# Optimization experiments

Hardware: AMD Instinct MI355X
Metric: run time of the kernel (lower is better)

The kernel has to match this reference:

```python
"""Hybrid decoder trunk: DEPTH layers with Hymba-style parallel head groups.

Each layer:
  xn = RMSNorm(h)
  one combined input projection xn @ w_in, columns partitioned into
    [q | k | v | forget logits]  -> forgetting-attention head group (8 heads x 128)
    [u | v]                      -> chunked causal spatial-gating MLP head group (4 heads x 128)
    [pool channels]              -> multi-scale causal pooling head group (4 groups x 128)
  concat(head-group outputs) @ w_out added to the residual
  h += SwiGLU(RMSNorm(h))
  h += (p[i] @ w_ple_proj) * sigmoid(RMSNorm(h) @ w_ple_gate)   (per-layer input embedding)

Inputs:  x (BATCH, SEQ, D_MODEL), p (DEPTH, BATCH, SEQ, 256), per-layer weights stacked on a leading DEPTH axis.
Output:  (BATCH, SEQ, D_MODEL)
"""
import jax, jax.numpy as jnp
from jax import lax

D_MODEL = 2048
BATCH = 4
SEQ = 2048
DEPTH = 4

D_MIX = D_MODEL
HEAD_DIM = 128
ATTN_WIDTH = D_MIX // 2
N_ATTN_HEADS = ATTN_WIDTH // HEAD_DIM
GMLP_WIDTH = D_MIX // 4
N_GMLP_HEADS = 4
GMLP_HEAD_DIM = GMLP_WIDTH // N_GMLP_HEADS
POOL_WIDTH = D_MIX - ATTN_WIDTH - GMLP_WIDTH
N_POOL_GROUPS = 4
POOL_GROUP_DIM = POOL_WIDTH // N_POOL_GROUPS
POOL_WINDOWS = (2, 4, 8, 16)
CHUNK = 128
Q_BLOCK = 128
D_PLE = 256
D_FF = -(-8 * D_MODEL // (3 * 256)) * 256
EPS = 1e-6

D_PROJ = 3 * ATTN_WIDTH + N_ATTN_HEADS + 2 * GMLP_WIDTH + POOL_WIDTH
SPLIT_POINTS = (
    ATTN_WIDTH,
    2 * ATTN_WIDTH,
    3 * ATTN_WIDTH,
    3 * ATTN_WIDTH + N_ATTN_HEADS,
    3 * ATTN_WIDTH + N_ATTN_HEADS + GMLP_WIDTH,
    3 * ATTN_WIDTH + N_ATTN_HEADS + 2 * GMLP_WIDTH,
)


def rms_norm(x, gain):
    xf = x.astype(jnp.float32)
    y = xf * lax.rsqrt(jnp.mean(xf * xf, axis=-1, keepdims=True) + EPS)
    return (y * gain.astype(jnp.float32)).astype(x.dtype)


def fox_attention(q, k, v, log_f):
    """Forgetting attention. q,k,v: (B,S,H,Dh); log_f: (B,S,H) float32.
    logit[t,s] = q_t.k_s / sqrt(Dh) + sum_{s<j<=t} log f_j, causal. Returns (B,S,H*Dh)."""
    B, S, H, Dh = q.shape
    nb = S // Q_BLOCK
    c = jnp.cumsum(log_f, axis=1)
    q_blocks = q.reshape(B, nb, Q_BLOCK, H, Dh).transpose(1, 0, 3, 2, 4)
    cq_blocks = c.reshape(B, nb, Q_BLOCK, H).transpose(1, 0, 3, 2)
    pos_blocks = jnp.arange(S, dtype=jnp.int32).reshape(nb, Q_BLOCK)
    kh = k.transpose(0, 2, 1, 3)
    vh = v.transpose(0, 2, 1, 3)
    ck = c.transpose(0, 2, 1)
    kpos = jnp.arange(S, dtype=jnp.int32)
    scale = Dh ** -0.5

    def one_block(args):
        q_blk, cq_blk, qpos = args
        s = jnp.einsum('bhqd,bhkd->bhqk', q_blk, kh, preferred_element_type=jnp.float32) * scale
        s = s + (cq_blk[..., :, None] - ck[:, :, None, :])
        s = jnp.where(qpos[:, None] >= kpos[None, :], s, -jnp.inf)
        w = jax.nn.softmax(s, axis=-1)
        return jnp.einsum('bhqk,bhkd->bhqd', w.astype(vh.dtype), vh)

    out = lax.map(one_block, (q_blocks, cq_blocks, pos_blocks))
    return out.transpose(1, 0, 3, 2, 4).reshape(B, S, H * Dh)


def gmlp_mixer(u, v, v_gain, w_s, b_s):
    """Chunked causal spatial gating: u * (W_s v + b) within 128-position chunks.
    u,v: (B,S,GMLP_WIDTH); v_gain: (G,Dg); w_s: (G,CHUNK,CHUNK); b_s: (G,CHUNK)."""
    B, S, _ = u.shape
    nc = S // CHUNK
    u = jax.nn.gelu(u)
    v = jax.nn.gelu(v).reshape(B, S, N_GMLP_HEADS, GMLP_HEAD_DIM)
    v = rms_norm(v, v_gain).reshape(B, nc, CHUNK, N_GMLP_HEADS, GMLP_HEAD_DIM)
    w = w_s * jnp.tril(jnp.ones((CHUNK, CHUNK), w_s.dtype))[None]
    mixed = jnp.einsum('gts,bnsgc->bntgc', w, v) + b_s.T[None, None, :, :, None]
    return u * mixed.reshape(B, S, GMLP_WIDTH)


def pool_mixer(xp, w_pool, scale):
    """Multi-scale causal pooling: per channel group g, trailing mean over POOL_WINDOWS[g]
    positions minus the token, then per-group linear map and per-channel scale.
    xp: (B,S,POOL_WIDTH); w_pool: (G,Dp,Dp); scale: (POOL_WIDTH,)."""
    B, S, _ = xp.shape
    x4 = xp.reshape(B, S, N_POOL_GROUPS, POOL_GROUP_DIM)
    cs = jnp.cumsum(x4.astype(jnp.float32), axis=1)
    cpad = jnp.concatenate([jnp.zeros((B, 1, N_POOL_GROUPS, POOL_GROUP_DIM), jnp.float32), cs], axis=1)
    t = jnp.arange(S, dtype=jnp.int32)[:, None]
    win = jnp.asarray(POOL_WINDOWS, dtype=jnp.int32)[None, :]
    lo = jnp.maximum(t + 1 - win, 0)
    cnt = (t + 1 - lo).astype(jnp.float32)
    g_idx = jnp.arange(N_POOL_GROUPS, dtype=jnp.int32)[None, :]
    window_sum = cs - cpad[:, lo, g_idx, :]
    d = (window_sum / cnt[None, :, :, None] - x4.astype(jnp.float32)).astype(xp.dtype)
    y = jnp.einsum('bsgc,gcd->bsgd', d, w_pool)
    return y.reshape(B, S, POOL_WIDTH) * scale


def setup_inputs(seed: int = 0) -> dict:
    key = jax.random.key(seed)
    ks = jax.random.split(key, 20)
    f32 = jnp.float32

    def nrm(k, shape, s):
        return jax.random.normal(k, shape, f32) * s

    def gain(k, shape):
        return 1.0 + 0.05 * jax.random.normal(k, shape, f32)

    return {
        "x": jax.random.normal(ks[0], (BATCH, SEQ, D_MODEL), f32),
        "p": jax.random.normal(ks[1], (DEPTH, BATCH, SEQ, D_PLE), f32),
        "norm_mix": gain(ks[2], (DEPTH, D_MODEL)),
        "w_in": nrm(ks[3], (DEPTH, D_MODEL, D_PROJ), D_MODEL ** -0.5),
        "q_norm": gain(ks[4], (DEPTH, HEAD_DIM)),
        "k_norm": gain(ks[5], (DEPTH, HEAD_DIM)),
        "forget_bias": 3.0 + 0.5 * jax.random.normal(ks[6], (DEPTH, N_ATTN_HEADS), f32),
        "gmlp_v_norm": gain(ks[7], (DEPTH, N_GMLP_HEADS, GMLP_HEAD_DIM)),
        "gmlp_w_s": nrm(ks[8], (DEPTH, N_GMLP_HEADS, CHUNK, CHUNK), CHUNK ** -0.5),
        "gmlp_b_s": 1.0 + 0.1 * jax.random.normal(ks[9], (DEPTH, N_GMLP_HEADS, CHUNK), f32),
        "pool_w": nrm(ks[10], (DEPTH, N_POOL_GROUPS, POOL_GROUP_DIM, POOL_GROUP_DIM), POOL_GROUP_DIM ** -0.5),
        "pool_scale": 1.0 + 0.1 * jax.random.normal(ks[11], (DEPTH, POOL_WIDTH), f32),
        "w_out": nrm(ks[12], (DEPTH, D_MIX, D_MODEL), D_MIX ** -0.5),
        "norm_ffn": gain(ks[13], (DEPTH, D_MODEL)),
        "w_ffn_gate": nrm(ks[14], (DEPTH, D_MODEL, D_FF), D_MODEL ** -0.5),
        "w_ffn_up": nrm(ks[15], (DEPTH, D_MODEL, D_FF), D_MODEL ** -0.5),
        "w_ffn_down": nrm(ks[16], (DEPTH, D_FF, D_MODEL), D_FF ** -0.5),
        "norm_ple": gain(ks[17], (DEPTH, D_MODEL)),
        "w_ple_gate": nrm(ks[18], (DEPTH, D_MODEL, D_MODEL), D_MODEL ** -0.5),
        "w_ple_proj": nrm(ks[19], (DEPTH, D_PLE, D_MODEL), D_PLE ** -0.5),
    }


def reference(x, p, norm_mix, w_in, q_norm, k_norm, forget_bias, gmlp_v_norm, gmlp_w_s, gmlp_b_s,
              pool_w, pool_scale, w_out, norm_ffn, w_ffn_gate, w_ffn_up, w_ffn_down,
              norm_ple, w_ple_gate, w_ple_proj):
    B, S, _ = x.shape
    h = x
    for i in range(DEPTH):
        xn = rms_norm(h, norm_mix[i])
        proj = xn @ w_in[i]
        q, k, v, f_logit, gu, gv, xp = jnp.split(proj, SPLIT_POINTS, axis=-1)
        q = rms_norm(q.reshape(B, S, N_ATTN_HEADS, HEAD_DIM), q_norm[i])
        k = rms_norm(k.reshape(B, S, N_ATTN_HEADS, HEAD_DIM), k_norm[i])
        v = v.reshape(B, S, N_ATTN_HEADS, HEAD_DIM)
        log_f = jax.nn.log_sigmoid((f_logit + forget_bias[i]).astype(jnp.float32))
        y_attn = fox_attention(q, k, v, log_f)
        y_gmlp = gmlp_mixer(gu, gv, gmlp_v_norm[i], gmlp_w_s[i], gmlp_b_s[i])
        y_pool = pool_mixer(xp, pool_w[i], pool_scale[i])
        mix = jnp.concatenate([y_attn, y_gmlp, y_pool], axis=-1)
        h = h + mix @ w_out[i]
        xn = rms_norm(h, norm_ffn[i])
        h = h + (jax.nn.silu(xn @ w_ffn_gate[i]) * (xn @ w_ffn_up[i])) @ w_ffn_down[i]
        gate = jax.nn.sigmoid(rms_norm(h, norm_ple[i]) @ w_ple_gate[i])
        h = h + (p[i] @ w_ple_proj[i]) * gate
    return h
```

## Files before the change

kernel.hip:

```cpp
#include <hip/hip_runtime.h>
#include <hip/hip_cooperative_groups.h>
#include <cstdio>
#include <cstdint>
namespace cg = cooperative_groups;
#ifndef REP_PRO
#define REP_PRO 1
#define REP_A 1
#define REP_C 1
#define REP_ATT 1
#define REP_F 1
#define REP_N 1
#define REP_SYNC 1
#endif
namespace pg8 {
#define PG8_LAS __attribute__((address_space(3)))
typedef unsigned short bf16_t;
typedef short bf16x8 __attribute__((ext_vector_type(8)));
typedef float f32x4 __attribute__((ext_vector_type(4)));
typedef unsigned u32x4 __attribute__((ext_vector_type(4)));
constexpr int BM = 256, BK = 64, HALF = 128, HTB = HALF * BK * 2  , STAGE_BYTES = 8 * HTB, NXCD = 8, WGM = 8;

__host__ __device__ __forceinline__ int lds_byte(int r, int c) { const int st = (r >> 4) * 2 + (c >> 5), rr = r & 15, cc = c & 31, ob = rr * 64 + cc * 2; return st * 1024 + (ob ^ (((ob >> 9) & 1) << 5)); }
__host__ __device__ __forceinline__ void stage_rc(int b, int& R, int& C) { const int st = b / 1024, sb = b % 1024, swz = sb ^ (((sb >> 9) & 1) << 5); R = (st >> 1) * 16 + swz / 64; C = (st & 1) * 32 + (swz % 64) / 2; }
__host__ __device__ __forceinline__ int perm32(int rho) { const int n = rho >> 4, i = rho & 15; return 8 * (i >> 2) + 4 * n + (i & 3); }
// ... 155 lines not shown
        PG8_STAGE(PG8_SB(1, 0), cB + kstep, voffB); PG8_STAGE(PG8_SA(1, 0), cA + kstep, voffA); PG8_STAGE(PG8_SB(1, 1), cB + hstep + kstep, voffB);
        PG8_WAIT_V(6); PG8_BAR;
    } else {
        PG8_STAGE(PG8_SB(0, 0), cB, voffB); PG8_STAGE(PG8_SA(0, 0), cA, voffA); PG8_STAGE(PG8_SB(0, 1), cB + hstep, voffB); PG8_STAGE(PG8_SA(0, 1), cA + hstep, voffA);
        if (wr == 1) PG8_BAR;
        PG8_WAIT_V(4); PG8_BAR;
        PG8_STAGE(PG8_SB(1, 0), cB + kstep, voffB); PG8_STAGE(PG8_SA(1, 0), cA + kstep, voffA); PG8_STAGE(PG8_SB(1, 1), cB + hstep + kstep, voffB);
        PG8_WAIT_V(6); PG8_BAR;
    }
    for (;;) {
        const bool has_next = S.next(ui + 1, nxt);
        const char* nA = has_next ? (const char*)g.A + (size_t)nxt.pm * tstep : cA; const char* nB = has_next ? (const char*)g.Bt + (size_t)nxt.pn * tstep : cB;
        for (int t = 0; t < nt; t += 2) {
            const bool last = (t == nt - 2);
            const char* a1 = cA + (size_t)(t + 1) * kstep;
            const char* a2 = last ? nA : cA + (size_t)(t + 2) * kstep; const char* b2 = last ? nB : cB + (size_t)(t + 2) * kstep;
            const char* a3 = a2 + kstep; const char* b3 = b2 + kstep;
            if (last && has_next) S.a_ready(nxt);
            if constexpr (SP2) {
            PG8_LDB(B0, 0, 0); PG8_LDB(B1, 0, 1); PG8_SCHED; PG8_LDA(At, 0, 0); PG8_STAGE(PG8_SA(1, 1), a1 + hstep, voffA);
            PG8_WAIT_V(8); PG8_WAIT_L(0); PG8_BAR; PG8_MMA(0, 0, At, B0); PG8_MMA(0, 1, At, B1); PG8_BAR; PG8_SCHED;
            PG8_LDA(At, 0, 1); PG8_STAGE(PG8_SB(0, 0), b2, voffB); PG8_STAGE(PG8_SB(0, 1), b2 + hstep, voffB); PG8_STAGE(PG8_SA(0, 0), a2, voffA);
            PG8_WAIT_V(8); PG8_WAIT_L(0); PG8_BAR; PG8_MMA(1, 0, At, B0); PG8_MMA(1, 1, At, B1); PG8_BAR; PG8_SCHED;
            PG8_LDB(B0, 1, 0); PG8_LDB(B1, 1, 1); PG8_SCHED; PG8_LDA(At, 1, 0); PG8_STAGE(PG8_SA(0, 1), a2 + hstep, voffA);
            PG8_WAIT_V(8); PG8_WAIT_L(0); PG8_BAR; PG8_MMA(0, 0, At, B0); PG8_MMA(0, 1, At, B1); PG8_BAR; PG8_SCHED;
            PG8_LDA(At, 1, 1); PG8_STAGE(PG8_SB(1, 0), b3, voffB); PG8_STAGE(PG8_SB(1, 1), b3 + hstep, voffB); PG8_STAGE(PG8_SA(1, 0), a3, voffA);
            PG8_WAIT_V(8); PG8_WAIT_L(0); PG8_BAR; PG8_MMA(1, 0, At, B0); PG8_MMA(1, 1, At, B1); PG8_BAR; PG8_SCHED;
            } else {
            PG8_LDB(B0, 0, 0); PG8_SCHED; PG8_LDA(At, 0, 0); PG8_STAGE(PG8_SA(1, 1), a1 + hstep, voffA);
            PG8_WAIT_L(8); PG8_BAR; PG8_WAIT_L(0); PG8_MMA(0, 0, At, B0); PG8_BAR; PG8_SCHED;
            PG8_LDB(B1, 0, 1); PG8_STAGE(PG8_SB(0, 0), b2, voffB);
            PG8_BAR; PG8_WAIT_L(0); PG8_MMA(0, 1, At, B1); PG8_BAR;
            PG8_LDA(At, 0, 1); PG8_STAGE(PG8_SA(0, 0), a2, voffA);
            PG8_BAR; PG8_WAIT_L(0); PG8_MMA(1, 0, At, B0); PG8_BAR; PG8_SCHED;
            PG8_STAGE(PG8_SB(0, 1), b2 + hstep, voffB);
            PG8_WAIT_V(6); PG8_BAR; PG8_MMA(1, 1, At, B1); PG8_BAR;
            PG8_LDB(B0, 1, 0); PG8_SCHED; PG8_LDA(At, 1, 0); PG8_STAGE(PG8_SA(0, 1), a2 + hstep, voffA);
            PG8_WAIT_L(8); PG8_BAR; PG8_WAIT_L(0); PG8_MMA(0, 0, At, B0); PG8_BAR; PG8_SCHED;
            PG8_LDB(B1, 1, 1); PG8_STAGE(PG8_SB(1, 0), b3, voffB);
            PG8_BAR; PG8_WAIT_L(0); PG8_MMA(0, 1, At, B1); PG8_BAR;
            PG8_LDA(At, 1, 1); PG8_STAGE(PG8_SA(1, 0), a3, voffA);
            PG8_BAR; PG8_WAIT_L(0); PG8_MMA(1, 0, At, B0); PG8_BAR; PG8_SCHED;
            PG8_STAGE(PG8_SB(1, 1), b3 + hstep, voffB);
            PG8_WAIT_V(6); PG8_BAR; PG8_MMA(1, 1, At, B1); PG8_BAR;
            }
        }
        if constexpr (ALIGN_EPI) { if (wr == 0) PG8_BAR; }
        if constexpr (!Epi::AFTER_DRAIN) { E(acc, cur, wr, wc, fr, fq); S.done(cur); }
        if (!has_next) break;
#pragma unroll
        for (int a = 0; a < 2; ++a)
#pragma unroll
            for (int b = 0; b < 2; ++b)
#pragma unroll
                for (int m = 0; m < 4; ++m)
#pragma unroll
                    for (int n = 0; n < 2; ++n) acc[a][b][m][n] = (f32x4){0.f, 0.f, 0.f, 0.f};
        cur = nxt; cA = nA; cB = nB; ++ui;
        if constexpr (ALIGN_EPI) { if (wr == 1) PG8_BAR; }
    }
    PG8_WAIT_V(0);
    if constexpr (!ALIGN_EPI) { if (wr == 0) PG8_BAR; }
    PG8_BAR;
    if constexpr (Epi::AFTER_DRAIN) { E.fused(acc, cur, wr, wc, fr, fq, lds, wid, lane); S.done(cur); }
#undef PG8_SA
#undef PG8_SB
#undef PG8_STAGE
#undef PG8_LDA
#undef PG8_LDB
#undef PG8_MMA
#undef PG8_WAIT_V
#undef PG8_WAIT_L
#undef PG8_BAR
#undef PG8_SCHED
}
}

constexpr int M = 8192, DM = 2048, SEQ = 2048, NPROJ = 4608, DPROJ_SRC = 4616, DFF = 5632, NGU = 11264, DPLE = 256, DEPTH = 4;
constexpr size_t SZ_WIN = (size_t)NPROJ * DM * 2, SZ_WOUT = (size_t)DM * DM * 2, SZ_WGU = (size_t)NGU * DM * 2, SZ_WDN = (size_t)DM * DFF * 2, SZ_WPG = SZ_WOUT, SZ_WPP = (size_t)DM * DPLE * 2;
constexpr size_t OFF_WIN = 0, OFF_WOUT = OFF_WIN + SZ_WIN, OFF_WGU = OFF_WOUT + SZ_WOUT, OFF_WDN = OFF_WGU + SZ_WGU, OFF_WPG = OFF_WDN + SZ_WDN, OFF_WPP = OFF_WPG + SZ_WPG, SZ_LAYER = OFF_WPP + SZ_WPP;
constexpr size_t WS_W = 1u << 20, WS_XN = WS_W + DEPTH * SZ_LAYER, WS_PROJ = WS_XN + (size_t)M * DM * 2, WS_MIX = WS_PROJ + (size_t)M * NPROJ * 2, WS_ACT = WS_MIX + (size_t)M * DM * 2,
                 WS_PP = WS_ACT + (size_t)M * DFF * 2, WS_PBF = WS_PP + (size_t)M * DM * 2, WS_LOGF = WS_PBF + (size_t)DEPTH * M * DPLE * 2, WS_CUM = WS_LOGF + (size_t)M * 8 * 4, WS_END = WS_CUM + (size_t)M * 8 * 4;
constexpr int LDS_BYTES = 147456;
constexpr float EPS = 1e-6f;

typedef unsigned short bf16;
typedef unsigned v4u __attribute__((ext_vector_type(4)));
typedef unsigned v2u __attribute__((ext_vector_type(2)));
typedef float f32x4 __attribute__((ext_vector_type(4)));
#define LAS __attribute__((address_space(3)))
#define LDS_WAIT() asm volatile("s_waitcnt lgkmcnt(0)" ::: "memory")
#define OPAQUE_TID() int tid; { int t_ = threadIdx.x; asm volatile("" : "+v"(t_)); tid = t_; } const int lane = tid & 63, wave = __builtin_amdgcn_readfirstlane(tid >> 6); (void)lane; (void)wave

__device__ __forceinline__ unsigned f2bf(float f) { unsigned u = __builtin_bit_cast(unsigned, f); return (u + 0x7fffu + ((u >> 16) & 1u)) >> 16; }
__device__ __forceinline__ unsigned pk2(float lo, float hi) { return f2bf(lo) | (f2bf(hi) << 16); }
__device__ __forceinline__ float bflo(unsigned w) { return __uint_as_float(w << 16); }
__device__ __forceinline__ float bfhi(unsigned w) { return __uint_as_float(w & 0xffff0000u); }
__device__ __forceinline__ float bf2f(bf16 v) { return __uint_as_float((unsigned)v << 16); }
__device__ __forceinline__ float wave_sum(float v) {
#pragma unroll
    for (int o = 1; o < 64; o <<= 1) v += __shfl_xor(v, o);
    return v;
}
__device__ __forceinline__ float gelu_tanh(float x) { const float y2 = 1.5957691216057308f * (x + 0.044715f * x * x * x); return x / (1.0f + __expf(-y2)); }
__device__ __forceinline__ float log_sigmoid(float x) { return fminf(x, 0.f) - __logf(1.0f + __expf(-fabsf(x))); }

__device__ __forceinline__ unsigned char* opq_ptr(unsigned char* p) { asm volatile("" : "+s"(p)); return p; }
struct Args { const float* in[20]; float* out; unsigned char* ws; };
enum { I_X = 0, I_P, I_NORM_MIX, I_W_IN, I_Q_NORM, I_K_NORM, I_FBIAS, I_GV_NORM, I_G_WS, I_G_BS, I_POOL_W, I_POOL_SCALE, I_W_OUT, I_NORM_FFN, I_W_GATE, I_W_UP, I_W_DOWN, I_NORM_PLE, I_W_PG, I_W_PP };

__device__ __forceinline__ void transpose_item(const float* W, int ldw, bf16* WT, int K, int k0, LAS float* scr, int lane) {
#pragma unroll 8
    for (int i = 0; i < 32; ++i) { const int kk = 2 * i + (lane >> 5); scr[kk * 33 + (lane & 31)] = W[(size_t)(k0 + kk) * ldw + (lane & 31)]; }
    LDS_WAIT(); asm volatile("" ::: "memory");
    const int c = lane & 7;
#pragma unroll
    for (int j = 0; j < 4; ++j) { const int n = (lane >> 3) + 8 * j; const LAS float* s = scr + (8 * c) * 33 + n;
        v4u o; o.x = pk2(s[0 * 33], s[1 * 33]); o.y = pk2(s[2 * 33], s[3 * 33]); o.z = pk2(s[4 * 33], s[5 * 33]); o.w = pk2(s[6 * 33], s[7 * 33]);
        *(v4u*)(WT + (size_t)n * K + k0 + 8 * c) = o; }
    LDS_WAIT(); asm volatile("" ::: "memory");
}

__device__ __forceinline__ void prologue_weights(const Args& a, LAS unsigned char* lds) {
    OPAQUE_TID();
    LAS float* scr = (LAS float*)(lds + wave * 16384);
    const int gw = blockIdx.x * 8 + wave, NGW = gridDim.x * 8;
    constexpr int I_IN = 32 * 144, I_OUT = 32 * 64, I_GU = 32 * 352, I_DN = 88 * 64, I_PG = 32 * 64, I_PPN = 4 * 64, I_L = I_IN + I_OUT + I_GU + I_DN + I_PG + I_PPN;
    for (int it = gw; it < DEPTH * I_L; it += NGW) {
        const int L = it / I_L; int r = it - L * I_L;
        unsigned char* wl = a.ws + WS_W + (size_t)L * SZ_LAYER;
        const float* src; int ldw, K, k0; bf16* dst;
        if (r < I_IN) { const int kb = r / 144, nb = r - kb * 144, n0 = nb * 32, c0 = n0 < 3072 ? n0 : n0 + 8;
            src = a.in[I_W_IN] + (size_t)L * DM * DPROJ_SRC + c0; ldw = DPROJ_SRC; K = DM; k0 = kb * 64; dst = (bf16*)(wl + OFF_WIN) + (size_t)n0 * DM; }
        else if ((r -= I_IN) < I_OUT) { const int kb = r / 64, nb = r - kb * 64, n0 = nb * 32;
            src = a.in[I_W_OUT] + (size_t)L * DM * DM + n0; ldw = DM; K = DM; k0 = kb * 64; dst = (bf16*)(wl + OFF_WOUT) + (size_t)n0 * DM; }
        else if ((r -= I_OUT) < I_GU) { const int kb = r / 352, nb = r - kb * 352, n0 = nb * 32, t = n0 >> 8, within = n0 & 255, half = within >> 7, j0 = within & 127;
            src = (half ? a.in[I_W_UP] : a.in[I_W_GATE]) + (size_t)L * DM * DFF + t * 128 + j0; ldw = DFF; K = DM; k0 = kb * 64; dst = (bf16*)(wl + OFF_WGU) + (size_t)n0 * DM; }
        else if ((r -= I_GU) < I_DN) { const int kb = r / 64, nb = r - kb * 64, n0 = nb * 32;
            src = a.in[I_W_DOWN] + (size_t)L * DFF * DM + n0; ldw = DM; K = DFF; k0 = kb * 64; dst = (bf16*)(wl + OFF_WDN) + (size_t)n0 * DFF; }
        else if ((r -= I_DN) < I_PG) { const int kb = r / 64, nb = r - kb * 64, n0 = nb * 32;
            src = a.in[I_W_PG] + (size_t)L * DM * DM + n0; ldw = DM; K = DM; k0 = kb * 64; dst = (bf16*)(wl + OFF_WPG) + (size_t)n0 * DM; }
        else { r -= I_PG; const int kb = r / 64, nb = r - kb * 64, n0 = nb * 32;
            src = a.in[I_W_PP] + (size_t)L * DPLE * DM + n0; ldw = DM; K = DPLE; k0 = kb * 64; dst = (bf16*)(wl + OFF_WPP) + (size_t)n0 * DPLE; }
        transpose_item(src, ldw, dst, K, k0, scr, lane);
    }
    { const size_t n8 = (size_t)DEPTH * M * DPLE / 8; const float* p = a.in[I_P]; bf16* pb = (bf16*)(a.ws + WS_PBF);
      for (size_t i = (size_t)blockIdx.x * 512 + tid; i < n8; i += (size_t)gridDim.x * 512) {
          const f32x4 x0 = *(const f32x4*)(p + i * 8), x1 = *(const f32x4*)(p + i * 8 + 4);
          v4u o; o.x = pk2(x0[0], x0[1]); o.y = pk2(x0[2], x0[3]); o.z = pk2(x1[0], x1[1]); o.w = pk2(x1[2], x1[3]);
          *(v4u*)(pb + i * 8) = o; } }
}

__device__ __forceinline__ void norm_phase(const float* h, const float* gain, bf16* xn, bool with_f, const float* win_l, const float* fbias, float* logf,
                                           unsigned char* lds) {
    OPAQUE_TID();
    float* wf = (float*)lds;
    if (with_f) {
        for (int c = tid; c < DM; c += 512) {
            const f32x4 x0 = *(const f32x4*)(win_l + (size_t)c * DPROJ_SRC + 3072), x1 = *(const f32x4*)(win_l + (size_t)c * DPROJ_SRC + 3076);
            wf[0 * DM + c] = x0[0]; wf[1 * DM + c] = x0[1]; wf[2 * DM + c] = x0[2]; wf[3 * DM + c] = x0[3];
            wf[4 * DM + c] = x1[0]; wf[5 * DM + c] = x1[1]; wf[6 * DM + c] = x1[2]; wf[7 * DM + c] = x1[3]; }
        __syncthreads();
    }
    const int gw = blockIdx.x * 8 + wave, NGW = gridDim.x * 8;
    f32x4 g[8];
#pragma unroll
    for (int j = 0; j < 8; ++j) g[j] = *(const f32x4*)(gain + 4 * lane + 256 * j);
    for (int row = gw; row < M; row += NGW) {
        const f32x4* xr = (const f32x4*)(h + (size_t)row * DM) + lane;
        f32x4 v[8]; float ss = 0.f;
#pragma unroll
        for (int j = 0; j < 8; ++j) { v[j] = xr[64 * j]; ss += (v[j][0] * v[j][0] + v[j][1] * v[j][1]) + (v[j][2] * v[j][2] + v[j][3] * v[j][3]); }
        ss = wave_sum(ss);
        const float rinv = 1.0f / sqrtf(ss * (1.0f / DM) + EPS);
        v2u* o8 = (v2u*)(xn + (size_t)row * DM) + lane;
#pragma unroll
        for (int j = 0; j < 8; ++j) { v[j] = v[j] * rinv * g[j]; v2u w; w.x = pk2(v[j][0], v[j][1]); w.y = pk2(v[j][2], v[j][3]); o8[64 * j] = w; }
        if (with_f) {
            float f[8];
#pragma unroll
            for (int hh = 0; hh < 8; ++hh) { float s = 0.f;
#pragma unroll
                for (int j = 0; j < 8; ++j) { const f32x4 w = *(const f32x4*)(wf + hh * DM + 4 * lane + 256 * j); s += (v[j][0] * w[0] + v[j][1] * w[1]) + (v[j][2] * w[2] + v[j][3] * w[3]); }
                f[hh] = wave_sum(s); asm volatile("" ::: "memory"); }
            float mine = f[0];
#pragma unroll
            for (int hh = 1; hh < 8; ++hh) mine = (lane == hh) ? f[hh] : mine;
            if (lane < 8) logf[(size_t)row * 8 + lane] = log_sigmoid(mine + fbias[lane]);
        }
    }
    if (with_f) __syncthreads();
}

__device__ __forceinline__ void post_phase(bf16* proj, const float* qg, const float* kg, const float* logf, float* cum) {
    OPAQUE_TID();
    const int gw = blockIdx.x * 8 + wave, NGW = gridDim.x * 8;
    const int d0 = 8 * (lane & 15);
    float gq[8], gk[8];
#pragma unroll
    for (int e = 0; e < 8; ++e) { gq[e] = qg[d0 + e]; gk[e] = kg[d0 + e]; }
    for (int row = gw; row < M; row += NGW) {
        v4u* pr = (v4u*)(proj + (size_t)row * NPROJ);
#pragma unroll
        for (int j = 0; j < 4; ++j) {
            const v4u w = pr[lane + 64 * j];
            float x[8] = {bflo(w.x), bfhi(w.x), bflo(w.y), bfhi(w.y), bflo(w.z), bfhi(w.z), bflo(w.w), bfhi(w.w)};
            float ss = 0.f;
#pragma unroll
            for (int e = 0; e < 8; ++e) ss += x[e] * x[e];
            ss += __shfl_xor(ss, 1); ss += __shfl_xor(ss, 2); ss += __shfl_xor(ss, 4); ss += __shfl_xor(ss, 8);
            const float rinv = 1.0f / sqrtf(ss * (1.0f / 128.0f) + EPS);
#pragma unroll
            for (int e = 0; e < 8; ++e) x[e] = x[e] * rinv * (j < 2 ? gq[e] : gk[e]);
            v4u o; o.x = pk2(x[0], x[1]); o.y = pk2(x[2], x[3]); o.z = pk2(x[4], x[5]); o.w = pk2(x[6], x[7]);
            pr[lane + 64 * j] = o;
        }
    }
    for (int bh = blockIdx.x; bh < 32; bh += gridDim.x) if (wave == 0) {
        const int b = bh >> 3, hh = bh & 7;
        float loc[32]; float run = 0.f;
#pragma unroll
        for (int i = 0; i < 32; ++i) { run += logf[((size_t)(b * SEQ + lane * 32 + i)) * 8 + hh]; loc[i] = run; }
        float inc = run;
#pragma unroll
        for (int o = 1; o < 64; o <<= 1) { const float t = __shfl_up(inc, o); if (lane >= o) inc += t; }
        const float excl = inc - run;
#pragma unroll
        for (int i = 0; i < 32; ++i) cum[(size_t)bh * SEQ + lane * 32 + i] = excl + loc[i];
    }
}

typedef short mm_bf16x8 __attribute__((ext_vector_type(8)));
constexpr int MXS = 136;

__device__ __forceinline__ void gmlp_mfma(const bf16* proj, const float* vgain, const float* wsp, const float* bs, bf16* mix, unsigned char* lds_) {
    bf16* Wl = (bf16*)lds_;
    bf16* Vt = (bf16*)lds_ + 128 * MXS;
    for (int item = blockIdx.x; item < 256; item += gridDim.x) {
        OPAQUE_TID();
        const int g = item & 3, n = (item >> 2) & 15, b = item >> 6;
        const size_t row0 = (size_t)b * SEQ + n * 128;
        { const float* wg = wsp + (size_t)g * 128 * 128;
#pragma unroll 4
          for (int i = 0; i < 8; ++i) { const int e = (i * 512 + tid) * 4, t = e >> 7, s = e & 127;
              const f32x4 w = *(const f32x4*)(wg + e);
              v2u o; o.x = pk2(s <= t ? w[0] : 0.f, s + 1 <= t ? w[1] : 0.f); o.y = pk2(s + 2 <= t ? w[2] : 0.f, s + 3 <= t ? w[3] : 0.f);
              *(v2u*)(Wl + t * MXS + s) = o; } }
        for (int i = 0; i < 16; ++i) { const int s = wave * 16 + i;
            const unsigned w = *(const unsigned*)(proj + (row0 + s) * NPROJ + 3584 + g * 128 + 2 * lane);
            const float v0 = gelu_tanh(bflo(w)), v1 = gelu_tanh(bfhi(w));
            const float ss = wave_sum(v0 * v0 + v1 * v1); const float rinv = 1.0f / sqrtf(ss * (1.0f / 128.0f) + EPS);
            Vt[(2 * lane) * MXS + s] = (bf16)f2bf(v0 * rinv * vgain[g * 128 + 2 * lane]); Vt[(2 * lane + 1) * MXS + s] = (bf16)f2bf(v1 * rinv * vgain[g * 128 + 2 * lane + 1]); }
        __syncthreads();
        { const int fr = lane & 15, fq = lane >> 4;
          f32x4 acc[8];
#pragma unroll
          for (int cb = 0; cb < 8; ++cb) acc[cb] = (f32x4){0.f, 0.f, 0.f, 0.f};
          const int nkc = (16 * (wave + 1) + 31) >> 5;
          for (int kc = 0; kc < nkc; ++kc) {
              const mm_bf16x8 af = *(const mm_bf16x8*)(Wl + (16 * wave + fr) * MXS + kc * 32 + fq * 8);
#pragma unroll
              for (int cb = 0; cb < 8; ++cb) { const mm_bf16x8 bf = *(const mm_bf16x8*)(Vt + (16 * cb + fr) * MXS + kc * 32 + fq * 8);
                  acc[cb] = __builtin_amdgcn_mfma_f32_16x16x32_bf16(bf, af, acc[cb], 0, 0, 0); } }
          const int t = 16 * wave + fr; const float bt = bs[g * 128 + t];
#pragma unroll
          for (int cb = 0; cb < 8; ++cb) { const int c = 16 * cb + 4 * fq;
              const v2u uw = *(const v2u*)(proj + (row0 + t) * NPROJ + 3072 + g * 128 + c);
              v2u o; o.x = pk2(gelu_tanh(bflo(uw.x)) * (acc[cb][0] + bt), gelu_tanh(bfhi(uw.x)) * (acc[cb][1] + bt));
              o.y = pk2(gelu_tanh(bflo(uw.y)) * (acc[cb][2] + bt), gelu_tanh(bfhi(uw.y)) * (acc[cb][3] + bt));
              *(v2u*)(mix + (row0 + t) * DM + 1024 + g * 128 + c) = o; } }
        __syncthreads();
    }
}

__device__ __forceinline__ void pool_mfma(const bf16* proj, const float* pw, const float* pscale, bf16* mix, unsigned char* lds_) {
    bf16* Wt = (bf16*)lds_;
    bf16* Dl = (bf16*)lds_ + 128 * MXS;
    for (int item = blockIdx.x; item < 256; item += gridDim.x) {
        OPAQUE_TID();
        const int g = item & 3, tb = item >> 2; const size_t row0 = (size_t)tb * 128; const int sbase = (tb * 128) % SEQ;
        const int win = 2 << g;
        { const float* wg = pw + (size_t)g * 128 * 128;
#pragma unroll 4
          for (int i = 0; i < 8; ++i) { const int e = (i * 512 + tid) * 4, c = e >> 7, dd = e & 127;
              const f32x4 w = *(const f32x4*)(wg + e);
              Wt[(dd + 0) * MXS + c] = (bf16)f2bf(w[0]); Wt[(dd + 1) * MXS + c] = (bf16)f2bf(w[1]); Wt[(dd + 2) * MXS + c] = (bf16)f2bf(w[2]); Wt[(dd + 3) * MXS + c] = (bf16)f2bf(w[3]); } }
        { const int r0 = wave * 16; const bf16* xp = proj + 4096 + g * 128 + 2 * lane;
          float x0[31], x1[31];
#pragma unroll
          for (int k = 0; k < 31; ++k) { const int r = r0 - 15 + k; unsigned w = 0u;
              if (sbase + r >= 0) w = *(const unsigned*)(xp + (size_t)((long)row0 + r) * NPROJ);
              x0[k] = bflo(w); x1[k] = bfhi(w); }
#pragma unroll
          for (int i = 0; i < 16; ++i) { const int k = i + 15, s = sbase + r0 + i;
              float s0 = 0.f, s1 = 0.f;
#pragma unroll
              for (int j = 0; j < 16; ++j) { if (j < win) { s0 += x0[k - j]; s1 += x1[k - j]; } }
              const int cnt = (s + 1 < win) ? (s + 1) : win; const float ic = 1.0f / (float)cnt;
              *(unsigned*)(Dl + (r0 + i) * MXS + 2 * lane) = pk2(s0 * ic - x0[k], s1 * ic - x1[k]); } }
        __syncthreads();
        { const int fr = lane & 15, fq = lane >> 4;
          f32x4 acc[8];
#pragma unroll
          for (int db = 0; db < 8; ++db) acc[db] = (f32x4){0.f, 0.f, 0.f, 0.f};
#pragma unroll
          for (int kc = 0; kc < 4; ++kc) {
              const mm_bf16x8 af = *(const mm_bf16x8*)(Dl + (16 * wave + fr) * MXS + kc * 32 + fq * 8);
#pragma unroll
              for (int db = 0; db < 8; ++db) { const mm_bf16x8 bf = *(const mm_bf16x8*)(Wt + (16 * db + fr) * MXS + kc * 32 + fq * 8);
                  acc[db] = __builtin_amdgcn_mfma_f32_16x16x32_bf16(bf, af, acc[db], 0, 0, 0); } }
          const int s = 16 * wave + fr;
#pragma unroll
          for (int db = 0; db < 8; ++db) { const int dd = 16 * db + 4 * fq; const f32x4 sc = *(const f32x4*)(pscale + g * 128 + dd);
// ... 196 lines not shown
    else { SLOAD_H(nxt.K, nxt.V, kbn); SBAR(); }
    SBAR();
    finishSM(pA0, pA1, alA, l_reg, pa0, pa1, pa2, pa3); SBAR();
    if constexpr (F32) {
#pragma unroll
        for (int e = 8; e < 16; ++e) S.tq[e] = *(const f32x4*)QROW(e); SBAR(); }
#undef QROW
    pv_tile<0, SK>(o, vb0, pa0, pa1, pa2, pa3, ACT(even ? NT - 2 : NT - 1));
    if (even) { MASKT(pB0, pB1, NT - 1); partialSM(pB0, pB1, m_reg, mnB, alB); __syncthreads(); RESC(alB);
        finishSM(pB0, pB1, alB, l_reg, pa0, pa1, pa2, pa3); SBAR(); pv_tile<1, SK>(o, vb0, pa0, pa1, pa2, pa3, ACT(NT - 1)); }
    SBAR(); SEAM_K0();
    if (hi == 0) li_l[r32] = l_reg; asm volatile("s_waitcnt lgkmcnt(0)" ::: "memory");
    float rli[16];
#pragma unroll
    for (int r = 0; r < 16; ++r) rli[r] = __builtin_amdgcn_rcpf(li_l[crow(r, hi)]);
    TOut* Ow = cur.O + (size_t)(wid * QBLK) * OP;
#pragma unroll
    for (int r = 0; r < 16; ++r) { const int orow = crow(r, hi);
#pragma unroll
        for (int d0 = 0; d0 < 4; ++d0) { const float v = o[d0][r] * rli[r];
            if constexpr (same_t<TOut, float>::v) { Ow[(size_t)orow * OP + d0 * 32 + r32] = v; }
            else { const float vn = __shfl_xor(v, 1);
                   if ((r32 & 1) == 0) *(unsigned*)(Ow + (size_t)orow * OP + d0 * 32 + r32) = cvtpk(v, vn); } } }
    if constexpr (F32) {
#pragma unroll
        for (int d0 = 0; d0 < 8; ++d0) (void)S.tq[2 * d0]; }
    __syncthreads();
#undef RESC
#undef KBASE
#undef ACT
#undef MASKT
#undef SEAM_K0
#undef HALF_STEP
}
#undef ROW
#undef VMW
#undef VMWN
#undef SLOAD_H
#undef SWRITE_HK
#undef SWRITE_HV
#undef SWRITE_H
#undef SLOAD_F
#undef SWRITE_KF
#undef SWRITE_VF

#undef KSWZ
#undef SBAR
}

__device__ __forceinline__ void attn_phase(const bf16* proj, const float* cum, bf16* mix, unsigned char* lds_) {
    char* lds = (char*)lds_;
    for (int item = blockIdx.x; item < 256; item += gridDim.x) {
        OPAQUE_TID();
        const int bh = (item & 7) * 4 + ((item >> 3) & 3), qb = 7 - (item >> 5);
        const int b = bh >> 3, hh = bh & 7;
        float* bias = (float*)(lds + fa::BIAS_OFF);
        const float* cb = cum + (size_t)bh * SEQ;
        const int nk = (qb + 1) * 256;
        for (int s = tid; s < nk; s += 512) bias[s] = -cb[s] * (1.0f / fa::SCALE);
        fa::BlockRef<bf16, bf16> cur;
        cur.Q = proj + (size_t)(b * SEQ + qb * 256) * NPROJ + hh * 128; cur.K = proj + (size_t)(b * SEQ) * NPROJ + 1024 + hh * 128; cur.V = cur.K + 1024;
        cur.O = mix + (size_t)(b * SEQ + qb * 256) * DM + hh * 128; cur.P0 = qb * 256;
        fa::Seam<bf16> S;
        fa::causal_swa_prime<bf16, bf16>(cur, SEQ, lds, S, tid);
        fa::causal_swa_block<bf16, bf16>(cur, cur, SEQ, SEQ, lds, S, tid);
    }
}

__global__ void __launch_bounds__(512, 2) fwd(Args a) {
    extern __shared__ __attribute__((aligned(16))) unsigned char lds[];
    cg::grid_group grid = cg::this_grid();
#define OPQ_WS() opq_ptr(a.ws)
#define XN ((bf16*)(OPQ_WS() + WS_XN))
#define PROJ ((bf16*)(OPQ_WS() + WS_PROJ))
#define MIX ((bf16*)(OPQ_WS() + WS_MIX))
#define ACT ((bf16*)(OPQ_WS() + WS_ACT))
#define PP ((bf16*)(OPQ_WS() + WS_PP))
#define PBF ((bf16*)(OPQ_WS() + WS_PBF))
#define LOGF ((float*)(OPQ_WS() + WS_LOGF))
#define CUM ((float*)(OPQ_WS() + WS_CUM))
#define H ((float*)opq_ptr((unsigned char*)a.out))
    PG8_LAS unsigned char* ring = (PG8_LAS unsigned char*)lds;
    const int G = gridDim.x, bx = blockIdx.x;

    for (int rep_ = 0; rep_ < REP_PRO; ++rep_) prologue_weights(a, (LAS unsigned char*)lds);
    norm_phase(a.in[I_X], a.in[I_NORM_MIX], XN, true, a.in[I_W_IN], a.in[I_FBIAS], LOGF, lds);
    grid.sync();

#pragma unroll 1
    for (int L = 0; L < DEPTH; ++L) {
#define WL(off) ((const bf16*)(OPQ_WS() + WS_W + (size_t)L * SZ_LAYER + (off)))
#define Win WL(OFF_WIN)
#define Wout WL(OFF_WOUT)
#define Wgu WL(OFF_WGU)
#define Wdn WL(OFF_WDN)
#define Wpg WL(OFF_WPG)
#define Wpp WL(OFF_WPP)
        for (int rep_ = 0; rep_ < REP_A; ++rep_) {
        { pg8::Gemm g{XN, Win, M, NPROJ, DM}; pg8::StaticOrder S; S.init(M, NPROJ, G, bx);
          pg8::EpiBf16<0> E{PROJ, NPROJ, nullptr, 0, 0, 1.f};
          pg8::gemm_phase<pg8::EpiBf16<0>, pg8::StaticOrder, true, true>(ring, g, S, E); }
        { pg8::Gemm g{PBF + (size_t)L * M * DPLE, Wpp, M, DM, DPLE}; pg8::StaticOrder S; S.init(M, DM, G, bx);
          pg8::EpiBf16<0> E{PP, DM, nullptr, 0, 0, 1.f};
          pg8::gemm_phase<pg8::EpiBf16<0>, pg8::StaticOrder, true, true>(ring, g, S, E); }
        }
        grid.sync();
        post_phase(PROJ, a.in[I_Q_NORM] + L * 128, a.in[I_K_NORM] + L * 128, LOGF, CUM);
        grid.sync();
        for (int rep_ = 0; rep_ < REP_C; ++rep_) {
        gmlp_mfma(PROJ, a.in[I_GV_NORM] + L * 512, a.in[I_G_WS] + (size_t)L * 4 * 128 * 128, a.in[I_G_BS] + L * 512, MIX, lds);
        pool_mfma(PROJ, a.in[I_POOL_W] + (size_t)L * 4 * 128 * 128, a.in[I_POOL_SCALE] + L * 512, MIX, lds);
        for (int rep2_ = 0; rep2_ < REP_ATT; ++rep2_) attn_phase(PROJ, CUM, MIX, lds);
        }
        for (int rep_ = 0; rep_ < REP_SYNC; ++rep_) grid.sync();
        { pg8::Gemm g{MIX, Wout, M, DM, DM}; pg8::StaticOrder S; S.init(M, DM, G, bx);
          pg8::EpiRes E{L == 0 ? a.in[I_X] : H, H, DM};
          pg8::gemm_phase<pg8::EpiRes, pg8::StaticOrder, true, true>(ring, g, S, E); }
        grid.sync();
        for (int rep_ = 0; rep_ < REP_N; ++rep_) norm_phase(H, a.in[I_NORM_FFN] + L * DM, XN, false, nullptr, nullptr, nullptr, lds);
        grid.sync();
        for (int rep_ = 0; rep_ < REP_F; ++rep_) { pg8::Gemm g{XN, Wgu, M, NGU, DM}; pg8::StaticOrder S; S.init(M, NGU, G, bx);
          pg8::EpiSwiglu E{ACT, DFF};
          pg8::gemm_phase<pg8::EpiSwiglu, pg8::StaticOrder, true, true>(ring, g, S, E); }
        grid.sync();
        { pg8::Gemm g{ACT, Wdn, M, DM, DFF}; pg8::StaticOrder S; S.init(M, DM, G, bx);
          pg8::EpiRes E{H, H, DM};
          pg8::gemm_phase<pg8::EpiRes, pg8::StaticOrder, true, true>(ring, g, S, E); }
        grid.sync();
        for (int rep_ = 0; rep_ < REP_N; ++rep_) norm_phase(H, a.in[I_NORM_PLE] + L * DM, XN, false, nullptr, nullptr, nullptr, lds);
        grid.sync();
        { pg8::Gemm g{XN, Wpg, M, DM, DM}; pg8::StaticOrder S; S.init(M, DM, G, bx);
          pg8::EpiPle E{H, H, PP, DM};
          pg8::gemm_phase<pg8::EpiPle, pg8::StaticOrder, true, true>(ring, g, S, E); }
        if (L + 1 < DEPTH) {
            grid.sync();
            norm_phase(H, a.in[I_NORM_MIX] + (L + 1) * DM, XN, true, a.in[I_W_IN] + (size_t)(L + 1) * DM * DPROJ_SRC, a.in[I_FBIAS] + (L + 1) * 8, LOGF, lds);
            grid.sync();
        }
    }
}

extern "C" void kernel_launch(void* const* d_in, const int* in_sizes, int n_in, void* d_out, int out_size, void* d_ws, size_t ws_size, hipStream_t stream) {
    static int grid = 0;
    if (grid == 0) {
        if (n_in != 20 || out_size != M * DM || ws_size < WS_END) { fprintf(stderr, "kernel_launch: unexpected shapes (n_in %d out %d ws %zu, need %zu)\n", n_in, out_size, ws_size, (size_t)WS_END); grid = -1; return; }
        int dev = 0, cus = 0, per_cu = 0;
        (void)hipGetDevice(&dev); (void)hipDeviceGetAttribute(&cus, hipDeviceAttributeMultiprocessorCount, dev);
        if (hipFuncSetAttribute((const void*)fwd, hipFuncAttributeMaxDynamicSharedMemorySize, LDS_BYTES) != hipSuccess) fprintf(stderr, "kernel_launch: hipFuncSetAttribute failed\n");
        if (hipOccupancyMaxActiveBlocksPerMultiprocessor(&per_cu, (const void*)fwd, 512, LDS_BYTES) != hipSuccess || per_cu < 1) { fprintf(stderr, "kernel_launch: occupancy query gave %d\n", per_cu); per_cu = 1; }
        (void)hipGetLastError();
        if (cus <= 0) cus = 256;
        grid = cus * per_cu;
    }
    if (grid < 0) return;
    Args a{};
    for (int i = 0; i < 20; ++i) a.in[i] = (const float*)d_in[i];
    a.out = (float*)d_out; a.ws = (unsigned char*)d_ws;
    void* args[] = {&a};
    hipError_t e = hipLaunchCooperativeKernel((void*)fwd, dim3(grid), dim3(512), args, LDS_BYTES, stream);
    if (e != hipSuccess) fprintf(stderr, "cooperative launch failed: %s (grid %d)\n", hipGetErrorString(e), grid);
}
```

Before: 5.138 ms.

## Replace cooperative grid.sync with hierarchical XCD barrier and retile weight prologue

Swaps every grid.sync in the persistent kernel for a custom two-level barrier. Blocks first arrive on a per-XCD counter, then one leader per XCD arrives on a global counter, with spin timeouts and barrier words zeroed by a memset before each launch. The weight-transpose prologue also moves from per-wave 32x64 tiles to per-block 128x128 tiles, using vectorised float4 loads that are software-pipelined through LDS. The goal is to cut grid-wide synchronisation latency and prologue conversion cost, at the price of hand-rolled memory-ordering logic and a reserved LDS slot at the end of the buffer.

```diff
diff --git a/kernel.hip b/kernel.hip
--- a/kernel.hip
+++ b/kernel.hip
@@ -261,6 +261,8 @@
 constexpr size_t WS_W = 1u << 20, WS_XN = WS_W + DEPTH * SZ_LAYER, WS_PROJ = WS_XN + (size_t)M * DM * 2, WS_MIX = WS_PROJ + (size_t)M * NPROJ * 2, WS_ACT = WS_MIX + (size_t)M * DM * 2,
                  WS_PP = WS_ACT + (size_t)M * DFF * 2, WS_PBF = WS_PP + (size_t)M * DM * 2, WS_LOGF = WS_PBF + (size_t)DEPTH * M * DPLE * 2, WS_CUM = WS_LOGF + (size_t)M * 8 * 4, WS_END = WS_CUM + (size_t)M * 8 * 4;
 constexpr int LDS_BYTES = 147456;
+constexpr int XB_LDS_OFF = LDS_BYTES - 64;
+constexpr size_t WS_BAR = 4096;
 constexpr float EPS = 1e-6f;
 
 typedef unsigned short bf16;
@@ -288,40 +290,52 @@
 struct Args { const float* in[20]; float* out; unsigned char* ws; };
 enum { I_X = 0, I_P, I_NORM_MIX, I_W_IN, I_Q_NORM, I_K_NORM, I_FBIAS, I_GV_NORM, I_G_WS, I_G_BS, I_POOL_W, I_POOL_SCALE, I_W_OUT, I_NORM_FFN, I_W_GATE, I_W_UP, I_W_DOWN, I_NORM_PLE, I_W_PG, I_W_PP };
 
-__device__ __forceinline__ void transpose_item(const float* W, int ldw, bf16* WT, int K, int k0, LAS float* scr, int lane) {
-#pragma unroll 8
-    for (int i = 0; i < 32; ++i) { const int kk = 2 * i + (lane >> 5); scr[kk * 33 + (lane & 31)] = W[(size_t)(k0 + kk) * ldw + (lane & 31)]; }
-    LDS_WAIT(); asm volatile("" ::: "memory");
-    const int c = lane & 7;
-#pragma unroll
-    for (int j = 0; j < 4; ++j) { const int n = (lane >> 3) + 8 * j; const LAS float* s = scr + (8 * c) * 33 + n;
-        v4u o; o.x = pk2(s[0 * 33], s[1 * 33]); o.y = pk2(s[2 * 33], s[3 * 33]); o.z = pk2(s[4 * 33], s[5 * 33]); o.w = pk2(s[6 * 33], s[7 * 33]);
-        *(v4u*)(WT + (size_t)n * K + k0 + 8 * c) = o; }
-    LDS_WAIT(); asm volatile("" ::: "memory");
-}
-
+struct TrItem { const float* src; bf16* dst; int ldw, K; };
+__device__ __forceinline__ TrItem tr_decode(const Args& a, int it) {
+    constexpr int I_IN = 16 * 36, I_OUT = 16 * 16, I_GU = 16 * 88, I_DN = 44 * 16, I_PG = 16 * 16, I_PPN = 2 * 16, I_L = I_IN + I_OUT + I_GU + I_DN + I_PG + I_PPN;
+    const int L = it / I_L; int r = it - L * I_L;
+    unsigned char* wl = a.ws + WS_W + (size_t)L * SZ_LAYER;
+    TrItem t;
+    if (r < I_IN) { const int kb = r / 36, nb = r - kb * 36, n0 = nb * 128, c0 = n0 < 3072 ? n0 : n0 + 8;
+        t.ldw = DPROJ_SRC; t.K = DM; t.src = a.in[I_W_IN] + (size_t)L * DM * DPROJ_SRC + (size_t)kb * 128 * DPROJ_SRC + c0; t.dst = (bf16*)(wl + OFF_WIN) + (size_t)n0 * DM + kb * 128; }
+    else if ((r -= I_IN) < I_OUT) { const int kb = r / 16, nb = r - kb * 16, n0 = nb * 128;
+        t.ldw = DM; t.K = DM; t.src = a.in[I_W_OUT] + (size_t)L * DM * DM + (size_t)kb * 128 * DM + n0; t.dst = (bf16*)(wl + OFF_WOUT) + (size_t)n0 * DM + kb * 128; }
+    else if ((r -= I_OUT) < I_GU) { const int kb = r / 88, nb = r - kb * 88, n0 = nb * 128, tt = nb >> 1, half = nb & 1;
+        t.ldw = DFF; t.K = DM; t.src = (half ? a.in[I_W_UP] : a.in[I_W_GATE]) + (size_t)L * DM * DFF + (size_t)kb * 128 * DFF + tt * 128; t.dst = (bf16*)(wl + OFF_WGU) + (size_t)n0 * DM + kb * 128; }
+    else if ((r -= I_GU) < I_DN) { const int kb = r / 16, nb = r - kb * 16, n0 = nb * 128;
+        t.ldw = DM; t.K = DFF; t.src = a.in[I_W_DOWN] + (size_t)L * DFF * DM + (size_t)kb * 128 * DM + n0; t.dst = (bf16*)(wl + OFF_WDN) + (size_t)n0 * DFF + kb * 128; }
+    else if ((r -= I_DN) < I_PG) { const int kb = r / 16, nb = r - kb * 16, n0 = nb * 128;
+        t.ldw = DM; t.K = DM; t.src = a.in[I_W_PG] + (size_t)L * DM * DM + (size_t)kb * 128 * DM + n0; t.dst = (bf16*)(wl + OFF_WPG) + (size_t)n0 * DM + kb * 128; }
+    else { r -= I_PG; const int kb = r / 16, nb = r - kb * 16, n0 = nb * 128;
+        t.ldw = DM; t.K = DPLE; t.src = a.in[I_W_PP] + (size_t)L * DPLE * DM + (size_t)kb * 128 * DM + n0; t.dst = (bf16*)(wl + OFF_WPP) + (size_t)n0 * DPLE + kb * 128; }
+    return t;
+}
 __device__ __forceinline__ void prologue_weights(const Args& a, LAS unsigned char* lds) {
     OPAQUE_TID();
-    LAS float* scr = (LAS float*)(lds + wave * 16384);
-    const int gw = blockIdx.x * 8 + wave, NGW = gridDim.x * 8;
-    constexpr int I_IN = 32 * 144, I_OUT = 32 * 64, I_GU = 32 * 352, I_DN = 88 * 64, I_PG = 32 * 64, I_PPN = 4 * 64, I_L = I_IN + I_OUT + I_GU + I_DN + I_PG + I_PPN;
-    for (int it = gw; it < DEPTH * I_L; it += NGW) {
-        const int L = it / I_L; int r = it - L * I_L;
-        unsigned char* wl = a.ws + WS_W + (size_t)L * SZ_LAYER;
-        const float* src; int ldw, K, k0; bf16* dst;
-        if (r < I_IN) { const int kb = r / 144, nb = r - kb * 144, n0 = nb * 32, c0 = n0 < 3072 ? n0 : n0 + 8;
-            src = a.in[I_W_IN] + (size_t)L * DM * DPROJ_SRC + c0; ldw = DPROJ_SRC; K = DM; k0 = kb * 64; dst = (bf16*)(wl + OFF_WIN) + (size_t)n0 * DM; }
-        else if ((r -= I_IN) < I_OUT) { const int kb = r / 64, nb = r - kb * 64, n0 = nb * 32;
-            src = a.in[I_W_OUT] + (size_t)L * DM * DM + n0; ldw = DM; K = DM; k0 = kb * 64; dst = (bf16*)(wl + OFF_WOUT) + (size_t)n0 * DM; }
-        else if ((r -= I_OUT) < I_GU) { const int kb = r / 352, nb = r - kb * 352, n0 = nb * 32, t = n0 >> 8, within = n0 & 255, half = within >> 7, j0 = within & 127;
-            src = (half ? a.in[I_W_UP] : a.in[I_W_GATE]) + (size_t)L * DM * DFF + t * 128 + j0; ldw = DFF; K = DM; k0 = kb * 64; dst = (bf16*)(wl + OFF_WGU) + (size_t)n0 * DM; }
-        else if ((r -= I_GU) < I_DN) { const int kb = r / 64, nb = r - kb * 64, n0 = nb * 32;
-            src = a.in[I_W_DOWN] + (size_t)L * DFF * DM + n0; ldw = DM; K = DFF; k0 = kb * 64; dst = (bf16*)(wl + OFF_WDN) + (size_t)n0 * DFF; }
-        else if ((r -= I_DN) < I_PG) { const int kb = r / 64, nb = r - kb * 64, n0 = nb * 32;
-            src = a.in[I_W_PG] + (size_t)L * DM * DM + n0; ldw = DM; K = DM; k0 = kb * 64; dst = (bf16*)(wl + OFF_WPG) + (size_t)n0 * DM; }
-        else { r -= I_PG; const int kb = r / 64, nb = r - kb * 64, n0 = nb * 32;
-            src = a.in[I_W_PP] + (size_t)L * DPLE * DM + n0; ldw = DM; K = DPLE; k0 = kb * 64; dst = (bf16*)(wl + OFF_WPP) + (size_t)n0 * DPLE; }
-        transpose_item(src, ldw, dst, K, k0, scr, lane);
+    constexpr int NITEMS = DEPTH * (16 * 36 + 16 * 16 + 16 * 88 + 44 * 16 + 16 * 16 + 2 * 16);
+    constexpr int RSB = 272;
+    const int ng = tid & 31, kg = tid >> 5;
+    const int orow = tid >> 4, och = tid & 15;
+    f32x4 v[8];
+    int it = blockIdx.x;
+    TrItem cur;
+    if (it < NITEMS) { cur = tr_decode(a, it);
+#pragma unroll
+        for (int r = 0; r < 8; ++r) v[r] = *(const f32x4*)(cur.src + (size_t)(8 * kg + r) * cur.ldw + 4 * ng); }
+    while (it < NITEMS) {
+#pragma unroll
+        for (int j = 0; j < 4; ++j) { v4u o; o.x = pk2(v[0][j], v[1][j]); o.y = pk2(v[2][j], v[3][j]); o.z = pk2(v[4][j], v[5][j]); o.w = pk2(v[6][j], v[7][j]);
+            *(LAS v4u*)(lds + (4 * ng + j) * RSB + 16 * kg) = o; }
+        __syncthreads();
+        const int nit = it + gridDim.x; const TrItem out = cur;
+        if (nit < NITEMS) { cur = tr_decode(a, nit);
+#pragma unroll
+            for (int r = 0; r < 8; ++r) v[r] = *(const f32x4*)(cur.src + (size_t)(8 * kg + r) * cur.ldw + 4 * ng); }
+#pragma unroll
+        for (int j = 0; j < 4; ++j) { const int n = orow + 32 * j; const v4u o = *(const LAS v4u*)(lds + n * RSB + 16 * och);
+            *(v4u*)(out.dst + (size_t)n * out.K + 8 * och) = o; }
+        __syncthreads();
+        it = nit;
     }
     { const size_t n8 = (size_t)DEPTH * M * DPLE / 8; const float* p = a.in[I_P]; bf16* pb = (bf16*)(a.ws + WS_PBF);
       for (size_t i = (size_t)blockIdx.x * 512 + tid; i < n8; i += (size_t)gridDim.x * 512) {
@@ -408,6 +422,75 @@
         for (int i = 0; i < 32; ++i) cum[(size_t)bh * SEQ + lane * 32 + i] = excl + loc[i];
     }
 }
+
+#define XB_TMO      128
+#define XB_XCNT(j)  (256  + 64 * (j))
+#define XB_XSUB(j)  (1280 + 64 * (j))
+#define XB_XGEN(j)  (2304 + 64 * (j))
+#define XB_TOP      3328
+#define XB_TOPGEN   3392
+#define XCD_BAR_WORDS 3456
+#define XB_SPIN_CAP (1u << 18)
+
+__device__ __forceinline__ unsigned xb_ld(unsigned* p)              { return __hip_atomic_load(p, __ATOMIC_RELAXED, __HIP_MEMORY_SCOPE_AGENT); }
+__device__ __forceinline__ unsigned xb_add(unsigned* p, unsigned v) { return __hip_atomic_fetch_add(p, v, __ATOMIC_RELAXED, __HIP_MEMORY_SCOPE_AGENT); }
+__device__ __forceinline__ unsigned xb_xcc_id() { return (unsigned)__builtin_amdgcn_s_getreg((3 << 11) | 20) & 0xFu; }
+#define XB_SPIN(cond, bar) do { unsigned _sp = 0; while (cond) { __builtin_amdgcn_s_sleep(1); \
+    if ((++_sp & 255u) == 0u) { if (xb_ld(&(bar)[XB_TMO])) break; if (_sp > XB_SPIN_CAP) { atomicAdd(&(bar)[XB_TMO], 1u); break; } } } } while (0)
+
+struct XcdBarrier {
+    unsigned* bar; unsigned x;
+    volatile LAS unsigned* st;
+};
+
+__device__ __forceinline__ XcdBarrier xcd_barrier_post(unsigned* bar, volatile LAS unsigned* st) {
+    XcdBarrier b; b.bar = bar; b.x = xb_xcc_id(); b.st = st;
+    if (threadIdx.x == 0) (void)xb_add(&bar[XB_XCNT(b.x)], 1u);
+    return b;
+}
+__device__ __forceinline__ void xcd_barrier_complete(unsigned* bar, unsigned x, unsigned& nloc, unsigned& nx) {
+    const unsigned G = gridDim.x * gridDim.y * gridDim.z;
+    unsigned sum, cnt, mine, sp = 0u;
+    for (;;) {
+        sum = 0u; cnt = 0u; mine = 0u;
+#pragma unroll
+        for (unsigned j = 0; j < 16; ++j) { const unsigned c = xb_ld(&bar[XB_XCNT(j)]); sum += c; cnt += (c > 0u) ? 1u : 0u; mine = (j == x) ? c : mine; }
+        if (sum == G) break;
+        __builtin_amdgcn_s_sleep(1);
+        if ((++sp & 255u) == 0u) { if (xb_ld(&bar[XB_TMO])) break; if (sp > XB_SPIN_CAP) { atomicAdd(&bar[XB_TMO], 1u); break; } }
+    }
+    nloc = mine > 0u ? mine : 1u; nx = cnt > 0u ? cnt : 1u;
+}
+
+__device__ __forceinline__ void xcd_barrier(const XcdBarrier& b) {
+    asm volatile("s_waitcnt vmcnt(0)" ::: "memory");
+    __syncthreads();
+    if (threadIdx.x == 0) {
+        unsigned* bar = b.bar;
+        __builtin_amdgcn_s_waitcnt(0);
+        unsigned nloc = b.st[0], nx = b.st[1];
+        if (nloc == 0u) { xcd_barrier_complete(bar, b.x, nloc, nx); b.st[0] = nloc; b.st[1] = nx; }
+        const unsigned old = xb_add(&bar[XB_XSUB(b.x)], 1u);
+        const unsigned gen = old / nloc;
+        if (old + 1u == (gen + 1u) * nloc) {
+            __builtin_amdgcn_fence(__ATOMIC_RELEASE, "agent");
+            asm volatile("s_waitcnt vmcnt(0)" ::: "memory");
+            const unsigned og = xb_add(&bar[XB_TOP], 1u);
+            const unsigned tg = og / nx;
+            if (og + 1u == (tg + 1u) * nx) xb_add(&bar[XB_TOPGEN], 1u);
+            else XB_SPIN(xb_ld(&bar[XB_TOPGEN]) == tg, bar);
+            __builtin_amdgcn_fence(__ATOMIC_ACQUIRE, "agent");
+            xb_add(&bar[XB_XGEN(b.x)], 1u);
+            asm volatile("s_waitcnt vmcnt(0)" ::: "memory");
+        } else {
+            XB_SPIN(xb_ld(&bar[XB_XGEN(b.x)]) == gen, bar);
+            __builtin_amdgcn_fence(__ATOMIC_ACQUIRE, "agent");
+            asm volatile("s_waitcnt vmcnt(0)" ::: "memory");
+        }
+    }
+    __syncthreads();
+}
+
 
 typedef short mm_bf16x8 __attribute__((ext_vector_type(8)));
 constexpr int MXS = 136;
@@ -770,6 +853,10 @@
 #define H ((float*)opq_ptr((unsigned char*)a.out))
     PG8_LAS unsigned char* ring = (PG8_LAS unsigned char*)lds;
     const int G = gridDim.x, bx = blockIdx.x;
+    { volatile LAS unsigned* st0 = (volatile LAS unsigned*)((LAS unsigned char*)lds + XB_LDS_OFF); if (threadIdx.x < 2) st0[threadIdx.x] = 0u; }
+    __syncthreads();
+    const XcdBarrier xbar = xcd_barrier_post((unsigned*)(a.ws + WS_BAR), (volatile LAS unsigned*)((LAS unsigned char*)lds + XB_LDS_OFF));
+#define GRID_SYNC() xcd_barrier(xbar)
 
     for (int rep_ = 0; rep_ < REP_PRO; ++rep_) prologue_weights(a, (LAS unsigned char*)lds);
     norm_phase(a.in[I_X], a.in[I_NORM_MIX], XN, true, a.in[I_W_IN], a.in[I_FBIAS], LOGF, lds);
@@ -792,38 +879,38 @@
           pg8::EpiBf16<0> E{PP, DM, nullptr, 0, 0, 1.f};
           pg8::gemm_phase<pg8::EpiBf16<0>, pg8::StaticOrder, true, true>(ring, g, S, E); }
         }
-        grid.sync();
+        GRID_SYNC();
         post_phase(PROJ, a.in[I_Q_NORM] + L * 128, a.in[I_K_NORM] + L * 128, LOGF, CUM);
-        grid.sync();
+        GRID_SYNC();
         for (int rep_ = 0; rep_ < REP_C; ++rep_) {
         gmlp_mfma(PROJ, a.in[I_GV_NORM] + L * 512, a.in[I_G_WS] + (size_t)L * 4 * 128 * 128, a.in[I_G_BS] + L * 512, MIX, lds);
         pool_mfma(PROJ, a.in[I_POOL_W] + (size_t)L * 4 * 128 * 128, a.in[I_POOL_SCALE] + L * 512, MIX, lds);
         for (int rep2_ = 0; rep2_ < REP_ATT; ++rep2_) attn_phase(PROJ, CUM, MIX, lds);
         }
-        for (int rep_ = 0; rep_ < REP_SYNC; ++rep_) grid.sync();
+        for (int rep_ = 0; rep_ < REP_SYNC; ++rep_) GRID_SYNC();
         { pg8::Gemm g{MIX, Wout, M, DM, DM}; pg8::StaticOrder S; S.init(M, DM, G, bx);
           pg8::EpiRes E{L == 0 ? a.in[I_X] : H, H, DM};
           pg8::gemm_phase<pg8::EpiRes, pg8::StaticOrder, true, true>(ring, g, S, E); }
-        grid.sync();
+        GRID_SYNC();
         for (int rep_ = 0; rep_ < REP_N; ++rep_) norm_phase(H, a.in[I_NORM_FFN] + L * DM, XN, false, nullptr, nullptr, nullptr, lds);
-        grid.sync();
+        GRID_SYNC();
         for (int rep_ = 0; rep_ < REP_F; ++rep_) { pg8::Gemm g{XN, Wgu, M, NGU, DM}; pg8::StaticOrder S; S.init(M, NGU, G, bx);
           pg8::EpiSwiglu E{ACT, DFF};
           pg8::gemm_phase<pg8::EpiSwiglu, pg8::StaticOrder, true, true>(ring, g, S, E); }
-        grid.sync();
+        GRID_SYNC();
         { pg8::Gemm g{ACT, Wdn, M, DM, DFF}; pg8::StaticOrder S; S.init(M, DM, G, bx);
           pg8::EpiRes E{H, H, DM};
           pg8::gemm_phase<pg8::EpiRes, pg8::StaticOrder, true, true>(ring, g, S, E); }
-        grid.sync();
+        GRID_SYNC();
         for (int rep_ = 0; rep_ < REP_N; ++rep_) norm_phase(H, a.in[I_NORM_PLE] + L * DM, XN, false, nullptr, nullptr, nullptr, lds);
-        grid.sync();
+        GRID_SYNC();
         { pg8::Gemm g{XN, Wpg, M, DM, DM}; pg8::StaticOrder S; S.init(M, DM, G, bx);
           pg8::EpiPle E{H, H, PP, DM};
           pg8::gemm_phase<pg8::EpiPle, pg8::StaticOrder, true, true>(ring, g, S, E); }
         if (L + 1 < DEPTH) {
-            grid.sync();
+            GRID_SYNC();
             norm_phase(H, a.in[I_NORM_MIX] + (L + 1) * DM, XN, true, a.in[I_W_IN] + (size_t)(L + 1) * DM * DPROJ_SRC, a.in[I_FBIAS] + (L + 1) * 8, LOGF, lds);
-            grid.sync();
+            GRID_SYNC();
         }
     }
 }
@@ -844,6 +931,7 @@
     Args a{};
     for (int i = 0; i < 20; ++i) a.in[i] = (const float*)d_in[i];
     a.out = (float*)d_out; a.ws = (unsigned char*)d_ws;
+    if (hipMemsetAsync((char*)d_ws + WS_BAR, 0, XCD_BAR_WORDS * 4, stream) != hipSuccess) fprintf(stderr, "kernel_launch: memset of barrier words failed\n");
     void* args[] = {&a};
     hipError_t e = hipLaunchCooperativeKernel((void*)fwd, dim3(grid), dim3(512), args, LDS_BYTES, stream);
     if (e != hipSuccess) fprintf(stderr, "cooperative launch failed: %s (grid %d)\n", hipGetErrorString(e), grid);
```

Measured after the change: 4.482 ms. 1.15x faster.
